# Kernel tuning notes

Hardware: AMD Instinct MI355X
Metric: run time of the kernel (lower is better)

The kernel has to match this reference:

```python
"""Two layers of a hybrid decoder trunk: macaron SwiGLU FFN -> parallel [differential attention | MoBA block-sparse attention] merged by per-channel sigmoid gates -> macaron SwiGLU FFN, all sub-layers with sandwich RMSNorm.

Inputs: x (BATCH, SEQ, D_MODEL) float32; per-layer parameters stacked on a leading DEPTH axis.
Output: (BATCH, SEQ, D_MODEL).
"""
import math
import jax, jax.numpy as jnp
from jax import lax

D_MODEL = 2048
BATCH = 4
SEQ = 4096
DEPTH = 2

DIFF_HEADS = 8
DIFF_HEAD_DIM = 64
DIFF_QK_WIDTH = DIFF_HEADS * 2 * DIFF_HEAD_DIM
DIFF_V_WIDTH = DIFF_HEADS * 2 * DIFF_HEAD_DIM
DIFF_Q_BLOCK = 128
MOBA_HEADS = 8
MOBA_HEAD_DIM = 128
MOBA_WIDTH = MOBA_HEADS * MOBA_HEAD_DIM
MOBA_BLOCK = 256
MOBA_TOPK = 3
MOBA_Q_CHUNK = 32
ROPE_THETA = 500000.0
ROT_FRAC_DIV = 4
D_FF = 5632
N_BRANCHES = 2
IN_WIDTH = 2 * DIFF_QK_WIDTH + DIFF_V_WIDTH + 3 * MOBA_WIDTH + N_BRANCHES * D_MODEL
NORM_EPS = 1e-6
SUBLN_EPS = 1e-5
NEG_INF = -1e30


def rms_norm(x, g, eps=NORM_EPS):
    xf = x.astype(jnp.float32)
    y = xf * lax.rsqrt(jnp.mean(xf * xf, axis=-1, keepdims=True) + eps)
    return (y * g.astype(jnp.float32)).astype(x.dtype)


def rope_tables(seq, head_dim):
    rot = head_dim // ROT_FRAC_DIV
    inv = jnp.power(ROPE_THETA, -jnp.arange(0, rot, 2, dtype=jnp.float32) / rot)
    ang = jnp.arange(seq, dtype=jnp.float32)[:, None] * inv[None, :]
    return jnp.cos(ang), jnp.sin(ang)


def apply_partial_rope(x, cos, sin):
    half = cos.shape[-1]
    rot = 2 * half
    xr, xp = x[..., :rot], x[..., rot:]
    x1, x2 = xr[..., :half], xr[..., half:]
    shape = (1, cos.shape[0]) + (1,) * (x.ndim - 3) + (half,)
    c = cos.reshape(shape).astype(x.dtype)
    s = sin.reshape(shape).astype(x.dtype)
    return jnp.concatenate([x1 * c - x2 * s, x2 * c + x1 * s, xp], axis=-1)


def swiglu(h, w_gu, w_down):
    gu = h @ w_gu
    g, u = gu[..., :D_FF], gu[..., D_FF:]
    return (jax.nn.silu(g) * u) @ w_down


def diff_attention(q, k, v, lq1, lk1, lq2, lk2, subln_g, lambda_init, cos, sin):
    B, S = q.shape[0], q.shape[1]
    q = apply_partial_rope(q, cos, sin)
    k = apply_partial_rope(k, cos, sin)
    f32 = jnp.float32
    lam = (jnp.exp(jnp.sum(lq1.astype(f32) * lk1.astype(f32)))
           - jnp.exp(jnp.sum(lq2.astype(f32) * lk2.astype(f32))) + lambda_init)
    scale = DIFF_HEAD_DIM ** -0.5
    nq = S // DIFF_Q_BLOCK
    qb = q.reshape(B, nq, DIFF_Q_BLOCK, DIFF_HEADS, 2, DIFF_HEAD_DIM).transpose(1, 0, 2, 3, 4, 5)
    starts = jnp.arange(nq, dtype=jnp.int32) * DIFF_Q_BLOCK
    k_pos = jnp.arange(S, dtype=jnp.int32)

    def block(args):
        q_blk, start = args
        s = jnp.einsum('bqhcd,bkhcd->bhcqk', q_blk, k).astype(f32) * scale
        q_pos = start + jnp.arange(DIFF_Q_BLOCK, dtype=jnp.int32)
        s = jnp.where(k_pos[None, :] <= q_pos[:, None], s, NEG_INF)
        p = jax.nn.softmax(s, axis=-1)
        a = p[:, :, 0] - lam * p[:, :, 1]
        return jnp.einsum('bhqk,bkhe->bqhe', a.astype(v.dtype), v)

    o = lax.map(block, (qb, starts))
    o = o.transpose(1, 0, 2, 3, 4).reshape(B, S, DIFF_HEADS, 2 * DIFF_HEAD_DIM)
    o = rms_norm(o, subln_g, SUBLN_EPS) * (1.0 - lambda_init)
    return o.reshape(B, S, DIFF_V_WIDTH)


def moba_attention(q, k, v, cos, sin):
    B, S, H, hd = q.shape
    f32 = jnp.float32
    q = apply_partial_rope(q, cos, sin).transpose(0, 2, 1, 3)
    k = apply_partial_rope(k, cos, sin).transpose(0, 2, 1, 3)
    v = v.transpose(0, 2, 1, 3)
    nb = -(-S // MOBA_BLOCK)
    s_pad = nb * MOBA_BLOCK
    pad = ((0, 0), (0, 0), (0, s_pad - S), (0, 0))
    kp = jnp.pad(k, pad)
    vp = jnp.pad(v, pad)
    kb = kp.reshape(B, H, nb, MOBA_BLOCK, hd)
    vb = vp.reshape(B, H, nb, MOBA_BLOCK, hd)
    k_mean = jnp.mean(kb.astype(f32), axis=3)
    topk = min(MOBA_TOPK, nb)
    scale = hd ** -0.5
    nc = S // MOBA_Q_CHUNK
    qc = q.reshape(B, H, nc, MOBA_Q_CHUNK, hd).transpose(2, 0, 1, 3, 4)
    starts = jnp.arange(nc, dtype=jnp.int32) * MOBA_Q_CHUNK
    blk_ids = jnp.arange(nb, dtype=jnp.int32)
    b_idx = jnp.arange(B)[:, None, None, None]
    h_idx = jnp.arange(H)[None, :, None, None]

    def chunk(args):
        q_c, start = args
        own = start // MOBA_BLOCK
        q_pos = start + jnp.arange(MOBA_Q_CHUNK, dtype=jnp.int32)
        g = jnp.einsum('bhqd,bhnd->bhqn', q_c.astype(f32), k_mean)
        g = jnp.where(blk_ids < own, g, NEG_INF)
        _, sel = lax.top_k(g, topk)
        valid = sel < own
        k_sel = kb[b_idx, h_idx, sel]
        v_sel = vb[b_idx, h_idx, sel]
        s_sel = jnp.einsum('bhqd,bhqrkd->bhqrk', q_c, k_sel).astype(f32) * scale
        s_sel = jnp.where(valid[..., None], s_sel, NEG_INF)
        k_own = lax.dynamic_slice_in_dim(kp, own * MOBA_BLOCK, MOBA_BLOCK, axis=2)
        v_own = lax.dynamic_slice_in_dim(vp, own * MOBA_BLOCK, MOBA_BLOCK, axis=2)
        s_own = jnp.einsum('bhqd,bhkd->bhqk', q_c, k_own).astype(f32) * scale
        own_pos = own * MOBA_BLOCK + jnp.arange(MOBA_BLOCK, dtype=jnp.int32)
        s_own = jnp.where(own_pos[None, :] <= q_pos[:, None], s_own, NEG_INF)
        s_all = jnp.concatenate(
            [s_own, s_sel.reshape(B, H, MOBA_Q_CHUNK, topk * MOBA_BLOCK)], axis=-1)
        p = jax.nn.softmax(s_all, axis=-1).astype(v.dtype)
        p_own = p[..., :MOBA_BLOCK]
        p_sel = p[..., MOBA_BLOCK:].reshape(B, H, MOBA_Q_CHUNK, topk, MOBA_BLOCK)
        return (jnp.einsum('bhqk,bhkd->bhqd', p_own, v_own)
                + jnp.einsum('bhqrk,bhqrkd->bhqd', p_sel, v_sel))

    o = lax.map(chunk, (qc, starts))
    return o.transpose(1, 0, 3, 2, 4).reshape(B, S, H * hd)


def setup_inputs(seed: int = 0) -> dict:
    key = jax.random.key(seed)
    ks = jax.random.split(key, 24)
    f32 = jnp.float32

    def nrm(k, shape, scale):
        return jax.random.normal(k, shape, f32) * scale

    def gain(k, shape):
        return 1.0 + 0.05 * jax.random.normal(k, shape, f32)

    L = DEPTH
    return {
        'x': jax.random.normal(ks[0], (BATCH, SEQ, D_MODEL), f32),
        'ffn1_pre_g': gain(ks[1], (L, D_MODEL)),
        'ffn1_w_gu': nrm(ks[2], (L, D_MODEL, 2 * D_FF), D_MODEL ** -0.5),
        'ffn1_w_down': nrm(ks[3], (L, D_FF, D_MODEL), D_FF ** -0.5),
        'ffn1_post_g': gain(ks[4], (L, D_MODEL)),
        'mix_pre_g': gain(ks[5], (L, D_MODEL)),
        'w_in': nrm(ks[6], (L, D_MODEL, IN_WIDTH), D_MODEL ** -0.5),
        'diff_lq1': nrm(ks[7], (L, DIFF_HEAD_DIM), 0.1),
        'diff_lk1': nrm(ks[8], (L, DIFF_HEAD_DIM), 0.1),
        'diff_lq2': nrm(ks[9], (L, DIFF_HEAD_DIM), 0.1),
        'diff_lk2': nrm(ks[10], (L, DIFF_HEAD_DIM), 0.1),
        'diff_subln_g': gain(ks[11], (L, 2 * DIFF_HEAD_DIM)),
        'w_branch_diff': nrm(ks[12], (L, DIFF_V_WIDTH, D_MODEL), DIFF_V_WIDTH ** -0.5),
        'w_branch_moba': nrm(ks[13], (L, MOBA_WIDTH, D_MODEL), MOBA_WIDTH ** -0.5),
        'w_out': nrm(ks[14], (L, D_MODEL, D_MODEL), D_MODEL ** -0.5),
        'mix_post_g': gain(ks[15], (L, D_MODEL)),
        'ffn2_pre_g': gain(ks[16], (L, D_MODEL)),
        'ffn2_w_gu': nrm(ks[17], (L, D_MODEL, 2 * D_FF), D_MODEL ** -0.5),
        'ffn2_w_down': nrm(ks[18], (L, D_FF, D_MODEL), D_FF ** -0.5),
        'ffn2_post_g': gain(ks[19], (L, D_MODEL)),
    }


def reference(x, ffn1_pre_g, ffn1_w_gu, ffn1_w_down, ffn1_post_g, mix_pre_g, w_in,
              diff_lq1, diff_lk1, diff_lq2, diff_lk2, diff_subln_g,
              w_branch_diff, w_branch_moba, w_out, mix_post_g,
              ffn2_pre_g, ffn2_w_gu, ffn2_w_down, ffn2_post_g):
    B, S, _ = x.shape
    cos_d, sin_d = rope_tables(S, DIFF_HEAD_DIM)
    cos_m, sin_m = rope_tables(S, MOBA_HEAD_DIM)
    o_qa = 0
    o_ka = o_qa + DIFF_QK_WIDTH
    o_va = o_ka + DIFF_QK_WIDTH
    o_qb = o_va + DIFF_V_WIDTH
    o_kb = o_qb + MOBA_WIDTH
    o_vb = o_kb + MOBA_WIDTH
    o_g = o_vb + MOBA_WIDTH
    for l in range(DEPTH):
        lambda_init = 0.8 - 0.6 * math.exp(-0.3 * l)
        h = rms_norm(x, ffn1_pre_g[l])
        x = x + 0.5 * rms_norm(swiglu(h, ffn1_w_gu[l], ffn1_w_down[l]), ffn1_post_g[l])
        h = rms_norm(x, mix_pre_g[l])
        proj = h @ w_in[l]
        qa = proj[..., o_qa:o_ka].reshape(B, S, DIFF_HEADS, 2, DIFF_HEAD_DIM)
        ka = proj[..., o_ka:o_va].reshape(B, S, DIFF_HEADS, 2, DIFF_HEAD_DIM)
        va = proj[..., o_va:o_qb].reshape(B, S, DIFF_HEADS, 2 * DIFF_HEAD_DIM)
        qm = proj[..., o_qb:o_kb].reshape(B, S, MOBA_HEADS, MOBA_HEAD_DIM)
        km = proj[..., o_kb:o_vb].reshape(B, S, MOBA_HEADS, MOBA_HEAD_DIM)
        vm = proj[..., o_vb:o_g].reshape(B, S, MOBA_HEADS, MOBA_HEAD_DIM)
        gate_a = jax.nn.sigmoid(proj[..., o_g:o_g + D_MODEL])
        gate_b = jax.nn.sigmoid(proj[..., o_g + D_MODEL:o_g + 2 * D_MODEL])
        ya = diff_attention(qa, ka, va, diff_lq1[l], diff_lk1[l], diff_lq2[l], diff_lk2[l],
                            diff_subln_g[l], lambda_init, cos_d, sin_d)
        yb = moba_attention(qm, km, vm, cos_m, sin_m)
        merged = gate_a * (ya @ w_branch_diff[l]) + gate_b * (yb @ w_branch_moba[l])
        x = x + rms_norm(merged @ w_out[l], mix_post_g[l])
        h = rms_norm(x, ffn2_pre_g[l])
        x = x + 0.5 * rms_norm(swiglu(h, ffn2_w_gu[l], ffn2_w_down[l]), ffn2_post_g[l])
    return x
```

## Files before the change

kernel.hip:

```cpp
#include <hip/hip_runtime.h>
#include <hip/hip_cooperative_groups.h>
#include <cstdio>
#include <cstdint>
namespace cg = cooperative_groups;

constexpr int DM = 2048, NB = 4, SEQ = 4096, NL = 2, TOK = NB * SEQ;
constexpr int DFF = 5632, INW = 10240, QKVW = 6144, GW = 4096;
constexpr float LOG2E = 1.4426950408889634f;
namespace pg8 {
#define PG8_LAS __attribute__((address_space(3)))
typedef unsigned short bf16_t;
typedef short bf16x8 __attribute__((ext_vector_type(8)));
typedef float f32x4 __attribute__((ext_vector_type(4)));
typedef unsigned u32x4 __attribute__((ext_vector_type(4)));
constexpr int BM = 256, BK = 64, HALF = 128, HTB = HALF * BK * 2  , STAGE_BYTES = 8 * HTB, NXCD = 8, WGM = 8;

__host__ __device__ __forceinline__ int lds_byte(int r, int c) { const int st = (r >> 4) * 2 + (c >> 5), rr = r & 15, cc = c & 31, ob = rr * 64 + cc * 2; return st * 1024 + (ob ^ (((ob >> 9) & 1) << 5)); }
__host__ __device__ __forceinline__ void stage_rc(int b, int& R, int& C) { const int st = b / 1024, sb = b % 1024, swz = sb ^ (((sb >> 9) & 1) << 5); R = (st >> 1) * 16 + swz / 64; C = (st & 1) * 32 + (swz % 64) / 2; }
__host__ __device__ __forceinline__ int perm32(int rho) { const int n = rho >> 4, i = rho & 15; return 8 * (i >> 2) + 4 * n + (i & 3); }

struct Unit { int pm, pn; };
struct Gemm { const bf16_t* A; const bf16_t* Bt; int M, N, K; };

struct StaticOrder {
// ... 18 lines not shown
        const int L = i * G + c; if (L >= nwg) return false;
        const int w = (L % NXCD) * q + L / NXCD;
        const int gid = w / nig, rem = w % nig;
        u.pm = gid * WGM + (rem % WGM); u.pn = rem / WGM; return true;
    }
    __device__ __forceinline__ void a_ready(const Unit&) const {}
    __device__ __forceinline__ void done(const Unit&) const {}
};

typedef float f32x2_cv __attribute__((ext_vector_type(2))); typedef __bf16 bf16x2_cv __attribute__((ext_vector_type(2)));
__device__ __forceinline__ unsigned cvt_pk_bf16(float lo, float hi) { const f32x2_cv v = {lo, hi}; const bf16x2_cv b = __builtin_convertvector(v, bf16x2_cv); return __builtin_bit_cast(unsigned, b); }
typedef unsigned u32x2 __attribute__((ext_vector_type(2)));
__device__ __forceinline__ float bf_lo(unsigned w) { return __uint_as_float(w << 16); }
__device__ __forceinline__ float bf_hi(unsigned w) { return __uint_as_float(w & 0xffff0000u); }
__device__ __forceinline__ float fast_sigmoid(float v) { return __builtin_amdgcn_rcpf(1.0f + __builtin_amdgcn_exp2f(-v * 1.4426950408889634f)); }

struct EpiStore {
    static constexpr bool PERM = true, AFTER_DRAIN = false;
    bf16_t* O; int ldc;
    __device__ __forceinline__ void operator()(const f32x4 (&acc)[2][2][4][2], const Unit& u, int wr, int wc, int fr, int fq) const {
        const int row0 = u.pm * BM + wr * 64 + fr, col0 = u.pn * BM + wc * 32 + 8 * fq;
#pragma unroll
        for (int ai = 0; ai < 2; ++ai)
#pragma unroll
            for (int m = 0; m < 4; ++m) { bf16_t* rowp = O + (size_t)(row0 + ai * HALF + m * 16) * ldc + col0;
#pragma unroll
                for (int bj = 0; bj < 2; ++bj) { const f32x4 v0 = acc[ai][bj][m][0], v1 = acc[ai][bj][m][1];
                    u32x4 w; w.x = cvt_pk_bf16(v0[0], v0[1]); w.y = cvt_pk_bf16(v0[2], v0[3]); w.z = cvt_pk_bf16(v1[0], v1[1]); w.w = cvt_pk_bf16(v1[2], v1[3]);
                    *(u32x4*)(rowp + bj * HALF) = w; } }
    }
};
struct EpiSwiglu {
    static constexpr bool PERM = true, AFTER_DRAIN = false;
    bf16_t* O; int ldc; const float* rstd;
    __device__ __forceinline__ void operator()(const f32x4 (&acc)[2][2][4][2], const Unit& u, int wr, int wc, int fr, int fq) const {
        const int row0 = u.pm * BM + wr * 64 + fr, col0 = u.pn * HALF + wc * 32 + 8 * fq;
#pragma unroll
        for (int ai = 0; ai < 2; ++ai)
#pragma unroll
            for (int m = 0; m < 4; ++m) { bf16_t* rowp = O + (size_t)(row0 + ai * HALF + m * 16) * ldc + col0;
                const float rs_ = rstd[row0 + ai * HALF + m * 16];
                float r[8];
#pragma unroll
                for (int n = 0; n < 2; ++n)
#pragma unroll
                    for (int j = 0; j < 4; ++j) { const float g = acc[ai][0][m][n][j] * rs_, up = acc[ai][1][m][n][j] * rs_; r[n * 4 + j] = g * up * fast_sigmoid(g); }
                u32x4 w; w.x = cvt_pk_bf16(r[0], r[1]); w.y = cvt_pk_bf16(r[2], r[3]); w.z = cvt_pk_bf16(r[4], r[5]); w.w = cvt_pk_bf16(r[6], r[7]);
                *(u32x4*)rowp = w; }
    }
};
struct EpiProj {
    static constexpr bool PERM = true, AFTER_DRAIN = false;
    bf16_t* QKV; bf16_t* G; const float* csd; const float* csm;
    const float* rstd; bf16_t* VT; float* kmean;
    __device__ __forceinline__ void operator()(const f32x4 (&acc)[2][2][4][2], const Unit& u, int wr, int wc, int fr, int fq) const {
        const int colt = u.pn * BM;
        const int row0 = u.pm * BM + wr * 64 + fr;
        const int region = colt < 2048 ? 0 : colt < 3072 ? 1 : colt < 5120 ? 2 : colt < 6144 ? 1 : 3;
        const float qs = colt < 1024 ? 0.125f * LOG2E : (colt >= 3072 && colt < 4096) ? 0.08838834764831845f * LOG2E : 1.0f;
        const bool kmt = colt >= 4096 && colt < 5120;
        float ksum[2][8];
#pragma unroll
        for (int bj = 0; bj < 2; ++bj)
#pragma unroll
            for (int e = 0; e < 8; ++e) ksum[bj][e] = 0.f;
#pragma unroll
        for (int ai = 0; ai < 2; ++ai)
#pragma unroll
            for (int m = 0; m < 4; ++m) {
                const int row = row0 + ai * HALF + m * 16; const int pos = row & (SEQ - 1);
                const float rs_ = rstd[row];
#pragma unroll
                for (int bj = 0; bj < 2; ++bj) {
                    float v[8];
#pragma unroll
                    for (int n = 0; n < 2; ++n)
#pragma unroll
                        for (int j = 0; j < 4; ++j) v[n * 4 + j] = acc[ai][bj][m][n][j] * rs_;
                    if (region == 0) {
                        if ((wc & 1) == 0) {
                            float pr[8];
#pragma unroll
                            for (int e = 0; e < 8; ++e) pr[e] = __shfl_xor(v[e], 16);
                            if (fq < 2) {
                                const f32x4* cp = (const f32x4*)(csd + pos * 16);
                                const f32x4 c0 = cp[0], c1 = cp[1], s0 = cp[2], s1 = cp[3];
                                const float cs[8] = {c0[0], c0[1], c0[2], c0[3], c1[0], c1[1], c1[2], c1[3]};
                                const float sn[8] = {s0[0], s0[1], s0[2], s0[3], s1[0], s1[1], s1[2], s1[3]};
                                const float sg = fq == 0 ? -1.f : 1.f;
#pragma unroll
                                for (int e = 0; e < 8; ++e) v[e] = v[e] * cs[e] + sg * pr[e] * sn[e];
                            }
                        }
#pragma unroll
                        for (int e = 0; e < 8; ++e) v[e] *= qs;
                    } else if (region == 2) {
                        if (wc == 0) {
                            float pr[8];
#pragma unroll
                            for (int e = 0; e < 8; ++e) pr[e] = __shfl_xor(v[e], 32);
                            const f32x4* cp = (const f32x4*)(csm + pos * 32 + (fq & 1) * 8);
                            const f32x4 c0 = cp[0], c1 = cp[1], s0 = cp[4], s1 = cp[5];
                            const float cs[8] = {c0[0], c0[1], c0[2], c0[3], c1[0], c1[1], c1[2], c1[3]};
                            const float sn[8] = {s0[0], s0[1], s0[2], s0[3], s1[0], s1[1], s1[2], s1[3]};
                            const float sg = fq < 2 ? -1.f : 1.f;
#pragma unroll
                            for (int e = 0; e < 8; ++e) v[e] = v[e] * cs[e] + sg * pr[e] * sn[e];
                        }
#pragma unroll
                        for (int e = 0; e < 8; ++e) v[e] *= qs;
                        if (kmt) {
// ... 199 lines not shown
    }
    PG8_WAIT_V(0);
    if constexpr (!ALIGN_EPI) { if (wr == 0) PG8_BAR; }
    PG8_BAR;
    if constexpr (Epi::AFTER_DRAIN) { E.fused(acc, cur, wr, wc, fr, fq, lds, wid, lane); S.done(cur); }
#undef PG8_SA
#undef PG8_SB
#undef PG8_STAGE
#undef PG8_LDA
#undef PG8_LDB
#undef PG8_MMA
#undef PG8_WAIT_V
#undef PG8_WAIT_L
#undef PG8_BAR
#undef PG8_SCHED
}
}
namespace att {
#define LAS __attribute__((address_space(3)))
typedef unsigned short bf16_t;
typedef short bf16x8 __attribute__((ext_vector_type(8)));
typedef short s16x4 __attribute__((ext_vector_type(4)));
typedef float f32x16 __attribute__((ext_vector_type(16)));
typedef float f32x4 __attribute__((ext_vector_type(4)));
typedef unsigned u32x4 __attribute__((ext_vector_type(4)));
typedef unsigned u32x2 __attribute__((ext_vector_type(2)));
typedef float f32x2 __attribute__((ext_vector_type(2)));
constexpr int KP = 272, VP = 144, KBYTES = 64 * KP, VBYTES = 128 * VP, VRING = 2 * KBYTES, STAGE_ALL = 2 * KBYTES + 3 * VBYTES;
constexpr int OFF_SC = STAGE_ALL;
constexpr int OFF_KM = OFF_SC + 16384;
constexpr int OFF_RM = OFF_KM + 8192;
constexpr int OFF_TL = OFF_RM + 1024;
constexpr float NEG = -1e30f;
__device__ __forceinline__ int crow(int r, int hi) { return (r & 3) + 8 * (r >> 2) + 4 * hi; }
typedef __bf16 bf16x2_cv __attribute__((ext_vector_type(2)));
__device__ __forceinline__ unsigned pk2(float lo, float hi) { const f32x2 v = {lo, hi}; const bf16x2_cv b = __builtin_convertvector(v, bf16x2_cv); return __builtin_bit_cast(unsigned, b); }
__device__ __forceinline__ bf16x8 pack8(const f32x16& p, int b) {
    u32x4 w; w.x = pk2(p[b], p[b + 1]); w.y = pk2(p[b + 2], p[b + 3]); w.z = pk2(p[b + 4], p[b + 5]); w.w = pk2(p[b + 6], p[b + 7]);
    return __builtin_bit_cast(bf16x8, w);
}

template <int MODE>
__device__ __forceinline__ void attn_unit(LAS unsigned char* lds, const bf16_t* __restrict__ QKV, const bf16_t* __restrict__ VT, const float* __restrict__ kmean,
                                          bf16_t* __restrict__ Y, int b, int h, int qb, float lam, float oscale, const float* __restrict__ subg) {
    int tid_ = threadIdx.x; asm volatile("" : "+v"(tid_));
    const int tid = tid_, lane = tid & 63, r32 = lane & 31, hi = lane >> 5;
    const int wid = __builtin_amdgcn_readfirstlane(tid >> 6);
    constexpr int QROWS = MODE ? 256 : 128, NDK = MODE ? 8 : 4;
    const int slab = MODE ? wid : (wid >> 1), cmap = MODE ? 0 : (wid & 1);
    const int q0 = qb * QROWS, qpos = q0 + slab * 32 + r32;
    const size_t tokbase = (size_t)b * SEQ;
    const int qcol = MODE ? (3072 + h * 128) : (h * 128 + cmap * 64);
    const int kcol = MODE ? (4096 + h * 128) : (1024 + h * 128);
    const int koff = MODE ? 0 : cmap * 64;
    const bf16_t* VTb = VT + (size_t)(MODE * 32 + b * 8 + h) * 128 * SEQ;
    LAS int* tl = (LAS int*)(lds + OFF_TL);
    unsigned mymask = 0; int ntiles;
    if (MODE == 1) {
        LAS float* km = (LAS float*)(lds + OFF_KM); LAS float* sc = (LAS float*)(lds + OFF_SC); LAS unsigned* rm = (LAS unsigned*)(lds + OFF_RM);
        ((LAS f32x4*)km)[tid] = ((const f32x4*)(kmean + (size_t)(b * 8 + h) * 16 * 128))[tid];
        if (tid == 0) tl[65] = 0;
        __syncthreads();
        {
            const int q = tid >> 1, part = tid & 1;
            float a[8];
#pragma unroll
// ... 152 lines not shown
    int vso = 0, kso = 0; \
    _Pragma("unroll 1") \
    for (int i = 0; i < ntiles; ++i) { \
          const int kvt = TILE_AT(i); \
          LSTORE(kr0, kr1, vr0, vr1, kso, vso); \
          TILE_BARRIER(); \
          GLOAD(kr0, kr1, vr0, vr1, TILE_AT(i + 1 < ntiles ? i + 1 : ntiles - 1)); \
          STEP(kvt, kso, vso); \
          kso ^= KBYTES; vso = (vso == 2 * VBYTES) ? 0 : vso + VBYTES; \
    } } while (0)
    GLOAD(kr0, kr1, vr0, vr1, TILE_AT(0));
    if (trailing) {
        TILE_LOOP(STEP_TRAIL);
        if (actp) { PV_HALF(vsp, 0, pa0, pb0); PV_HALF(vsp, 2, pa1, pb1); }
    } else {
        TILE_LOOP(STEP_LEAD);
    }
#undef TILE_LOOP
#undef STEP_LEAD
#undef STEP_TRAIL
#undef PV_HALF
#undef SOFTMAX_HALF
#undef SOFTMAX_FULL
#undef QK_TILE
#undef SCHED_FENCE
#undef MX3
#undef TILE_BARRIER
#undef TILE_AT
#undef GLOAD
#undef LSTORE
    l += __shfl_xor(l, 32);
    const float inv = 1.0f / l;
    if (MODE == 1) {
        bf16_t* yp = Y + (tokbase + qpos) * 1024 + h * 128 + 4 * hi;
#pragma unroll
        for (int bl = 0; bl < 4; ++bl)
#pragma unroll
            for (int g = 0; g < 4; ++g) {
                u32x2 w; w.x = pk2(o[bl][4 * g] * inv, o[bl][4 * g + 1] * inv); w.y = pk2(o[bl][4 * g + 2] * inv, o[bl][4 * g + 3] * inv);
                *(u32x2*)(yp + bl * 32 + 8 * g) = w;
            }
        __syncthreads();
    } else {
        __syncthreads();
        LAS float* cb = (LAS float*)lds + (slab * 32 + r32) * 132 + 4 * hi;
        if (cmap == 1) {
#pragma unroll
            for (int bl = 0; bl < 4; ++bl)
#pragma unroll
                for (int g = 0; g < 4; ++g)
                    *(LAS f32x4*)(cb + bl * 32 + 8 * g) = (f32x4){o[bl][4 * g] * inv, o[bl][4 * g + 1] * inv, o[bl][4 * g + 2] * inv, o[bl][4 * g + 3] * inv};
        }
        __syncthreads();
        if (cmap == 0) {
            float ss = 0.f;
#pragma unroll
            for (int bl = 0; bl < 4; ++bl)
#pragma unroll
                for (int g = 0; g < 4; ++g) {
                    const f32x4 o2 = *(const LAS f32x4*)(cb + bl * 32 + 8 * g);
#pragma unroll
                    for (int e = 0; e < 4; ++e) { const float v = o[bl][4 * g + e] * inv - lam * o2[e]; o[bl][4 * g + e] = v; ss += v * v; }
                }
            ss += __shfl_xor(ss, 32);
            const float rs = rsqrtf(ss * (1.0f / 128.0f) + 1e-5f) * oscale;
            bf16_t* yp = Y + (tokbase + qpos) * 1024 + h * 128 + 4 * hi;
#pragma unroll
            for (int bl = 0; bl < 4; ++bl)
#pragma unroll
                for (int g = 0; g < 4; ++g) {
                    const f32x4 gg = *(const f32x4*)(subg + bl * 32 + 8 * g + 4 * hi);
                    u32x2 w; w.x = pk2(o[bl][4 * g] * rs * gg[0], o[bl][4 * g + 1] * rs * gg[1]); w.y = pk2(o[bl][4 * g + 2] * rs * gg[2], o[bl][4 * g + 3] * rs * gg[3]);
                    *(u32x2*)(yp + bl * 32 + 8 * g) = w;
                }
        }
        __syncthreads();
    }
}
#undef LAS
}

#define LAS __attribute__((address_space(3)))
typedef unsigned short bf16;
typedef unsigned v4u __attribute__((ext_vector_type(4)));
typedef unsigned v2u __attribute__((ext_vector_type(2)));
typedef float f32x4 __attribute__((ext_vector_type(4)));
constexpr int NWAVES = 8, NTHR = 512;
constexpr int LDS_BYTES = 147456;
constexpr size_t MiB = 1u << 20;
constexpr size_t WS_BAR = 65536;
constexpr int LDS_BARST = 131072 + 64;
constexpr size_t WS_RSTD = 3 * MiB;
constexpr size_t WS_CSD = 1 * MiB, WS_CSM = WS_CSD + 4096 * 16 * 4, WS_KMEAN = 2 * MiB;
constexpr size_t WS_WGU1 = 4 * MiB, WS_WDN1 = 48 * MiB, WS_WGU2 = 70 * MiB, WS_WDN2 = 114 * MiB, WS_WIN = 136 * MiB, WS_WBD = 176 * MiB, WS_WBM = 180 * MiB, WS_WO = 184 * MiB;
constexpr size_t WS_H = 192 * MiB, WS_YZ = 256 * MiB, WS_R1 = 320 * MiB  , WS_GATE = WS_R1 + 192 * MiB;
constexpr size_t WS_VT = 640 * MiB, WS_MRG = 704 * MiB, WS_YA = 768 * MiB, WS_YB = 800 * MiB, WS_END = 832 * MiB;

struct Params { const float* in[20]; float* out; unsigned char* ws; int ph_lo, ph_hi; };
enum { I_X = 0, I_F1PRE, I_F1GU, I_F1DN, I_F1POST, I_MIXPRE, I_WIN, I_LQ1, I_LK1, I_LQ2, I_LK2, I_SUBG, I_WBD, I_WBM, I_WO, I_MIXPOST, I_F2PRE, I_F2GU, I_F2DN, I_F2POST };

__device__ __forceinline__ unsigned f2bf(float f) { unsigned u = __builtin_bit_cast(unsigned, f); return (u + 0x7fffu + ((u >> 16) & 1u)) >> 16; }
__device__ __forceinline__ unsigned pk2(float lo, float hi) { return f2bf(lo) | (f2bf(hi) << 16); }
__device__ __forceinline__ float wave_sum(float v) {
#pragma unroll
    for (int o = 1; o < 64; o <<= 1) v += __shfl_xor(v, o);
    return v;
}
struct ConvItem { const float* W; bf16* WT; int K, N, item, gu; const float* gf; };
__device__ __forceinline__ void conv_load(const ConvItem& c, float (&wv)[32], int lane) {
    const int nblk = c.N / 32, kb = c.item / nblk, nb = c.item % nblk, k0 = 64 * kb, n0 = 32 * nb;
    const float* p = c.W + (size_t)(k0 + (lane >> 5)) * c.N + n0 + (lane & 31);
#pragma unroll
    for (int i = 0; i < 32; ++i) wv[i] = __builtin_nontemporal_load(p + (size_t)(2 * i) * c.N);
    if (c.gf) { const float* gp = c.gf + k0 + (lane >> 5);
#pragma unroll
        for (int i = 0; i < 32; ++i) wv[i] *= gp[2 * i]; }
}
__device__ __forceinline__ void conv_store(const ConvItem& c, const float (&wv)[32], LAS float* scr, int lane) {
    const int nblk = c.N / 32, kb = c.item / nblk, nb = c.item % nblk, k0 = 64 * kb, n0 = 32 * nb;
    int r0 = n0;
    if (c.gu) { const int up = n0 >= DFF ? 1 : 0, nn = n0 - up * DFF; r0 = (nn >> 7) * 256 + up * 128 + (nn & 127); }
#pragma unroll
    for (int i = 0; i < 32; ++i) scr[(2 * i + (lane >> 5)) * 33 + (lane & 31)] = wv[i];
    asm volatile("s_waitcnt lgkmcnt(0)" ::: "memory");
    const int cc = lane & 7;
#pragma unroll
    for (int j = 0; j < 4; ++j) { const int n = (lane >> 3) + 8 * j; const LAS float* sp = scr + (8 * cc) * 33 + n;
        v4u o; o.x = pk2(sp[0 * 33], sp[1 * 33]); o.y = pk2(sp[2 * 33], sp[3 * 33]); o.z = pk2(sp[4 * 33], sp[5 * 33]); o.w = pk2(sp[6 * 33], sp[7 * 33]);
        *(v4u*)(c.WT + (size_t)(r0 + n) * c.K + k0 + 8 * cc) = o; }
    asm volatile("s_waitcnt lgkmcnt(0)" ::: "memory");
}
typedef const __attribute__((address_space(4))) Params* KP;
__device__ __forceinline__ ConvItem conv_item(KP Pp, int layer, int it) {
    unsigned char* ws = Pp->ws;
    constexpr int I_GU = (DM / 64) * (2 * DFF / 32), I_DN = (DFF / 64) * (DM / 32), I_IN = (DM / 64) * (INW / 32), I_BR = (1024 / 64) * (DM / 32);
    const size_t lgu = (size_t)layer * DM * 2 * DFF, ldn = (size_t)layer * DFF * DM;
    int r = it;
    if (r < I_GU) return ConvItem{Pp->in[I_F1GU] + lgu, (bf16*)(ws + WS_WGU1), DM, 2 * DFF, r, 1, Pp->in[I_F1PRE] + layer * DM}; r -= I_GU;
    if (r < I_GU) return ConvItem{Pp->in[I_F2GU] + lgu, (bf16*)(ws + WS_WGU2), DM, 2 * DFF, r, 1, Pp->in[I_F2PRE] + layer * DM}; r -= I_GU;
    if (r < I_DN) return ConvItem{Pp->in[I_F1DN] + ldn, (bf16*)(ws + WS_WDN1), DFF, DM, r, 0, nullptr}; r -= I_DN;
    if (r < I_DN) return ConvItem{Pp->in[I_F2DN] + ldn, (bf16*)(ws + WS_WDN2), DFF, DM, r, 0, nullptr}; r -= I_DN;
    if (r < I_IN) return ConvItem{Pp->in[I_WIN] + (size_t)layer * DM * INW, (bf16*)(ws + WS_WIN), DM, INW, r, 0, Pp->in[I_MIXPRE] + layer * DM}; r -= I_IN;
    if (r < I_BR) return ConvItem{Pp->in[I_WBD] + (size_t)layer * 1024 * DM, (bf16*)(ws + WS_WBD), 1024, DM, r, 0, nullptr}; r -= I_BR;
    if (r < I_BR) return ConvItem{Pp->in[I_WBM] + (size_t)layer * 1024 * DM, (bf16*)(ws + WS_WBM), 1024, DM, r, 0, nullptr}; r -= I_BR;
    return ConvItem{Pp->in[I_WO] + (size_t)layer * DM * DM, (bf16*)(ws + WS_WO), DM, DM, r, 0, nullptr};
}
__device__ __forceinline__ void convert_weights(KP Pp, int layer, LAS unsigned char* lds, int gw, int ngw, int wave, int lane) {
    LAS float* scr = (LAS float*)(lds + wave * 16384);
    constexpr int I_GU = (DM / 64) * (2 * DFF / 32), I_DN = (DFF / 64) * (DM / 32), I_IN = (DM / 64) * (INW / 32), I_BR = (1024 / 64) * (DM / 32), I_OUT = (DM / 64) * (DM / 32);
    constexpr int NIT = 2 * I_GU + 2 * I_DN + I_IN + 2 * I_BR + I_OUT;
    for (int it = gw; it < NIT; it += 2 * ngw) {
        const bool two = it + ngw < NIT;
        const ConvItem a = conv_item(Pp, layer, it), b = conv_item(Pp, layer, two ? it + ngw : it);
        float wa[32], wb[32];
        conv_load(a, wa, lane); conv_load(b, wb, lane);
        conv_store(a, wa, scr, lane);
        if (two) conv_store(b, wb, scr, lane);
    }
}
template <bool XIN_BF, bool XOUT_BF>
__device__ __forceinline__ void ew_rows(const void* xsrc, void* xdst, bf16* xb2, const bf16* y, float scale, const float* gpost, float* rout, int gw, int ngw, int lane) {
    constexpr int NR = XIN_BF ? 4 : 2;
    for (int row0 = gw; row0 < TOK; row0 += NR * ngw) {
        v2u xb[XIN_BF ? NR : 1][8]; f32x4 xf[XIN_BF ? 1 : NR][8]; v2u yb[NR][8];
#pragma unroll
        for (int r = 0; r < NR; ++r) { const int row = (row0 + r * ngw < TOK) ? row0 + r * ngw : row0;
            if (XIN_BF) { const v2u* xr = (const v2u*)((const bf16*)xsrc + (size_t)row * DM) + lane;
#pragma unroll
                for (int j = 0; j < 8; ++j) xb[XIN_BF ? r : 0][j] = xr[64 * j];
            } else { const f32x4* xr = (const f32x4*)((const float*)xsrc + (size_t)row * DM) + lane;
#pragma unroll
                for (int j = 0; j < 8; ++j) xf[XIN_BF ? 0 : r][j] = xr[64 * j]; }
            if (y) { const v2u* yr = (const v2u*)(y + (size_t)row * DM) + lane;
#pragma unroll
                for (int j = 0; j < 8; ++j) yb[r][j] = yr[64 * j]; }
        }
        asm volatile("" ::: "memory");
#pragma unroll
        for (int r = 0; r < NR; ++r) { const int row = row0 + r * ngw; if (row >= TOK) break;
            f32x4 xv[8];
#pragma unroll
            for (int j = 0; j < 8; ++j) { if (XIN_BF) { const v2u w = xb[XIN_BF ? r : 0][j]; xv[j] = (f32x4){__uint_as_float(w.x << 16), __uint_as_float(w.x & 0xffff0000u), __uint_as_float(w.y << 16), __uint_as_float(w.y & 0xffff0000u)}; } else xv[j] = xf[XIN_BF ? 0 : r][j]; }
            if (y) {
                f32x4 yv[8]; float ss = 0.f;
#pragma unroll
                for (int j = 0; j < 8; ++j) { const v2u w = yb[r][j]; yv[j] = (f32x4){__uint_as_float(w.x << 16), __uint_as_float(w.x & 0xffff0000u), __uint_as_float(w.y << 16), __uint_as_float(w.y & 0xffff0000u)};
                    ss += (yv[j].x * yv[j].x + yv[j].y * yv[j].y) + (yv[j].z * yv[j].z + yv[j].w * yv[j].w); }
                const float rs = rsqrtf(wave_sum(ss) * (1.0f / DM) + 1e-6f) * scale;
#pragma unroll
                for (int j = 0; j < 8; ++j) { const f32x4 g = ((const f32x4*)gpost)[lane + 64 * j]; xv[j] = xv[j] + yv[j] * g * rs; }
            }
            if (xdst) {
                if (XOUT_BF) { v2u* xo = (v2u*)((bf16*)xdst + (size_t)row * DM) + lane;
#pragma unroll
                    for (int j = 0; j < 8; ++j) xo[64 * j] = (v2u){pk2(xv[j].x, xv[j].y), pk2(xv[j].z, xv[j].w)};
                } else { f32x4* xo = (f32x4*)((float*)xdst + (size_t)row * DM) + lane;
#pragma unroll
                    for (int j = 0; j < 8; ++j) xo[64 * j] = xv[j]; }
            }
            if (xb2) { v2u* xo = (v2u*)(xb2 + (size_t)row * DM) + lane;
#pragma unroll
                for (int j = 0; j < 8; ++j) xo[64 * j] = (v2u){pk2(xv[j].x, xv[j].y), pk2(xv[j].z, xv[j].w)}; }
            if (rout) {
                float s2 = 0.f;
#pragma unroll
                for (int j = 0; j < 8; ++j) s2 += (xv[j].x * xv[j].x + xv[j].y * xv[j].y) + (xv[j].z * xv[j].z + xv[j].w * xv[j].w);
                const float rs2 = rsqrtf(wave_sum(s2) * (1.0f / DM) + 1e-6f);
                if (lane == 0) rout[row] = rs2;
            }
        }
    }
}
__device__ __forceinline__ void build_tables(unsigned char* ws, int gtid, int ngt) {
    float* csd = (float*)(ws + WS_CSD); float* csm = (float*)(ws + WS_CSM);
    for (int i = gtid; i < SEQ * 24; i += ngt) {
        const int pos = i / 24, k = i % 24;
        const bool dd = k < 8; const int kk = dd ? k : k - 8;
        const float inv = __builtin_amdgcn_exp2f(-(float)kk * (dd ? 0.125f : 0.0625f) * 18.931568569324174f);
        const float ang = (float)pos * inv;
        float rev = ang * 0.15915494309189535f; rev = rev - __builtin_floorf(rev);
        const float c = __builtin_amdgcn_cosf(rev), sn = __builtin_amdgcn_sinf(rev);
        if (dd) { csd[pos * 16 + kk] = c; csd[pos * 16 + 8 + kk] = sn; } else { csm[pos * 32 + kk] = c; csm[pos * 32 + 16 + kk] = sn; }
    }
}
__device__ __forceinline__ void prep_phase(unsigned char* ws, LAS unsigned char* lds, int tid, int bx, int G) {
    const bf16* QKV = (const bf16*)(ws + WS_R1); bf16* VT = (bf16*)(ws + WS_VT); float* kmean = (float*)(ws + WS_KMEAN);
    for (int it = bx; it < 4096; it += G) {
        const int st = it & 63, hh = (it >> 6) & 7, b = (it >> 9) & 3, vt = it >> 11;
        const int s0 = st * 64, vcol = (vt ? 5120 : 2048) + hh * 128;
#pragma unroll
        for (int i = 0; i < 2; ++i) { const int id = tid + 512 * i, row = id >> 4, c = id & 15;
            const v4u w = *(const v4u*)(QKV + ((size_t)b * SEQ + s0 + row) * QKVW + vcol + c * 8);
            LAS unsigned* d = (LAS unsigned*)(lds + row * 260 + c * 16); d[0] = w.x; d[1] = w.y; d[2] = w.z; d[3] = w.w; }
        __syncthreads();
        { const int d = tid >> 2, sq = tid & 3; unsigned short e[16];
#pragma unroll
          for (int i = 0; i < 16; ++i) e[i] = *(const LAS unsigned short*)(lds + (16 * sq + i) * 260 + d * 2);
          v4u w0, w1;
          w0.x = e[0] | ((unsigned)e[1] << 16); w0.y = e[2] | ((unsigned)e[3] << 16); w0.z = e[4] | ((unsigned)e[5] << 16); w0.w = e[6] | ((unsigned)e[7] << 16);
          w1.x = e[8] | ((unsigned)e[9] << 16); w1.y = e[10] | ((unsigned)e[11] << 16); w1.z = e[12] | ((unsigned)e[13] << 16); w1.w = e[14] | ((unsigned)e[15] << 16);
          bf16* dst = VT + ((size_t)(vt * 32 + b * 8 + hh) * 128 + d) * SEQ + s0 + 16 * sq;
// ... 83 lines not shown
        } else {
            XB_SPIN(xb_ld(&bar[XB_XGEN(b.x)]) == gen, bar);
            __builtin_amdgcn_fence(__ATOMIC_ACQUIRE, "agent");
            asm volatile("s_waitcnt vmcnt(0)" ::: "memory");
        }
    }
    __syncthreads();
}

__global__ void __launch_bounds__(NTHR, 2) fwd_kernel(Params P) {
    extern __shared__ __attribute__((aligned(16))) unsigned char lds_raw[];
    LAS unsigned char* lds = (LAS unsigned char*)lds_raw;
    cg::grid_group grid = cg::this_grid();
    if (threadIdx.x < 2) ((LAS unsigned*)(lds + LDS_BARST))[threadIdx.x] = 0u;
    __syncthreads();
    int ph_lo, ph_hi;
    { KP k0 = (KP)__builtin_amdgcn_kernarg_segment_ptr(); ph_lo = k0->ph_lo; ph_hi = k0->ph_hi; }
#pragma unroll 1
    for (int ph = ph_lo; ph < ph_hi; ++ph) {
        KP Pp = (KP)__builtin_amdgcn_kernarg_segment_ptr(); asm volatile("" : "+s"(Pp));
        int tid_ = threadIdx.x; asm volatile("" : "+v"(tid_));
        int G = gridDim.x, bx = blockIdx.x; asm volatile("" : "+s"(G), "+s"(bx));
        unsigned char* ws = Pp->ws;
        bf16* H = (bf16*)(ws + WS_H); bf16* YZ = (bf16*)(ws + WS_YZ); bf16* ACT = (bf16*)(ws + WS_R1); bf16* QKV = (bf16*)(ws + WS_R1); bf16* GATE = (bf16*)(ws + WS_GATE);
        bf16* VT = (bf16*)(ws + WS_VT); bf16* MRG = (bf16*)(ws + WS_MRG); bf16* YA = (bf16*)(ws + WS_YA); bf16* YB = (bf16*)(ws + WS_YB);

        const int tid = tid_, lane = tid & 63, wave = __builtin_amdgcn_readfirstlane(tid >> 6);
        const int gw = bx * NWAVES + wave, ngw = G * NWAVES;
        if (ph >= 1 && (ph - 1) % 12 == 4) continue;
        if (ph == 0) {
            if (bx == 0) for (int w = tid; w < XCD_BAR_WORDS; w += NTHR) ((unsigned*)(ws + WS_BAR))[w] = 0u;
            build_tables(ws, bx * NTHR + tid, G * NTHR);
            convert_weights(Pp, 0, lds, gw, ngw, wave, lane);
            ew_rows<false, true>(Pp->in[I_X], nullptr, (bf16*)Pp->out, nullptr, 0.f, nullptr, (float*)(ws + WS_RSTD), gw, ngw, lane);
        } else {
            const int l = (ph - 1) / 12, k = (ph - 1) % 12;
#ifndef NO_GU
            if (k == 0 || k == 9) {
                pg8::Gemm g{(const bf16*)Pp->out, (const bf16*)(ws + (k == 0 ? WS_WGU1 : WS_WGU2)), TOK, 2 * DFF, DM};
                pg8::StaticOrderT<2 * DFF> S; S.init(TOK, 2 * DFF, G, bx);
                pg8::EpiSwiglu E{ACT, DFF, (const float*)(ws + WS_RSTD)};
                pg8::gemm_phase<pg8::EpiSwiglu, pg8::StaticOrderT<2 * DFF>, true, true>(lds, g, S, E);
            } else
#endif
#ifndef NO_ST
            if (k == 1 || k == 10) {
                pg8::Gemm g{ACT, (const bf16*)(ws + (k == 1 ? WS_WDN1 : WS_WDN2)), TOK, DM, DFF};
                pg8::StaticOrderT<DM> S; S.init(TOK, DM, G, bx);
                pg8::EpiStore E{YZ, DM};
                pg8::gemm_phase<pg8::EpiStore, pg8::StaticOrderT<DM>, true, true>(lds, g, S, E);
            } else if (k == 7) {
                pg8::Gemm g{MRG, (const bf16*)(ws + WS_WO), TOK, DM, DM};
                pg8::StaticOrderT<DM> S; S.init(TOK, DM, G, bx);
                pg8::EpiStore E{YZ, DM};
                pg8::gemm_phase<pg8::EpiStore, pg8::StaticOrderT<DM>, true, true>(lds, g, S, E);
            } else
#endif
#ifndef NO_EW
            if (k == 2 || k == 8 || k == 11) {
                const float* gpost = Pp->in[k == 2 ? I_F1POST : k == 8 ? I_MIXPOST : I_F2POST] + l * DM;
                const float* gpre = k == 2 ? Pp->in[I_MIXPRE] + l * DM : k == 8 ? Pp->in[I_F2PRE] + l * DM : Pp->in[I_F1PRE] + (l + 1) * DM;
                const bool last = (k == 11 && l + 1 == NL);
                if (k == 2 && bx == 0) for (int w = tid; w < NB * 8 * 16 * 128; w += NTHR) ((float*)(ws + WS_KMEAN))[w] = 0.f;
                const float sc = k == 8 ? 1.0f : 0.5f;
                bf16* XB = (bf16*)Pp->out; float* XF = (float*)(ws + WS_GATE);
                float* RS = (float*)(ws + WS_RSTD);
                if (k == 2 && l == 0) ew_rows<false, true>(Pp->in[I_X], XB, nullptr, YZ, sc, gpost, RS, gw, ngw, lane);
                else if (last) ew_rows<false, false>(XF, Pp->out, nullptr, YZ, sc, gpost, nullptr, gw, ngw, lane);
                else if (k == 8 && l + 1 == NL) ew_rows<true, false>(XB, XF, XB, YZ, sc, gpost, RS, gw, ngw, lane);
                else ew_rows<true, true>(XB, XB, nullptr, YZ, sc, gpost, RS, gw, ngw, lane);
                if (k == 11 && !last) convert_weights(Pp, l + 1, lds, gw, ngw, wave, lane);
            } else
#endif
#ifndef NO_PROJ
            if (k == 3) {
                pg8::Gemm g{(const bf16*)Pp->out, (const bf16*)(ws + WS_WIN), TOK, INW, DM};
                pg8::StaticOrderT<INW> S; S.init(TOK, INW, G, bx);
                pg8::EpiProj E{QKV, GATE, (const float*)(ws + WS_CSD), (const float*)(ws + WS_CSM), (const float*)(ws + WS_RSTD), VT, (float*)(ws + WS_KMEAN)};
                pg8::gemm_phase<pg8::EpiProj, pg8::StaticOrderT<INW>, true, true>(lds, g, S, E);
            } else
#endif
#ifndef NO_PREP
            if (k == 4) {
                prep_phase(ws, lds, tid, bx, G);
            } else
#endif
#ifndef NO_ATT
            if (k == 5) {
                const float linit = l == 0 ? 0.2f : 0.35550906759f;
                const float d1 = wave_sum(Pp->in[I_LQ1][l * 64 + lane] * Pp->in[I_LK1][l * 64 + lane]);
                const float d2 = wave_sum(Pp->in[I_LQ2][l * 64 + lane] * Pp->in[I_LK2][l * 64 + lane]);
                const float lam = __builtin_amdgcn_exp2f(d1 * LOG2E) - __builtin_amdgcn_exp2f(d2 * LOG2E) + linit;
                const int vcu = (G % 8 == 0) ? (bx % 8) * (G / 8) + bx / 8 : bx;
#ifndef REP_ATT
#define REP_ATT 1
#endif
                for (int rep = 0; rep < REP_ATT; ++rep)
                for (int u = vcu; u < 256; u += G) {
                    const int bh = u >> 3, s = u & 7, b = bh >> 3, hh = bh & 7;
                    att::attn_unit<1>(lds, QKV, VT, (const float*)(ws + WS_KMEAN), YB, b, hh, s, 0.f, 0.f, nullptr);
                    att::attn_unit<1>(lds, QKV, VT, (const float*)(ws + WS_KMEAN), YB, b, hh, 15 - s, 0.f, 0.f, nullptr);
#pragma unroll 1
                    for (int i = 0; i < 4; ++i) {
                        const int qb = i == 0 ? s : i == 1 ? 15 - s : i == 2 ? 16 + s : 31 - s;
                        att::attn_unit<0>(lds, QKV, VT, nullptr, YA, b, hh, qb, lam, 1.0f - linit, Pp->in[I_SUBG] + l * 128);
                    }
                }
            } else
#endif
#ifndef NO_BR
            if (k == 6) {
// ... 37 lines not shown
```

Baseline: 7.237 ms.

## Materialize normalized activations in row pass; stage attention outputs through LDS

The elementwise residual pass now writes the fully pre-normalized bf16 activation H (x*rstd*g_pre) for the next GEMM. Previously the pre-norm gain was folded into converted weights and rstd was applied in the GEMM epilogues, so the per-row rstd loads and multiplies in the SwiGLU and projection epilogues go away, along with the gain scaling during weight conversion. This costs one extra bf16 TOKxDM write per row pass. Separately, both attention output paths stage bf16 results in LDS and flush them as coalesced 16-byte row stores instead of scattered 8-byte global writes, at the cost of an extra barrier.

```diff
diff --git a/kernel.hip b/kernel.hip
--- a/kernel.hip
+++ b/kernel.hip
@@ -74,19 +74,18 @@
 };
 struct EpiSwiglu {
     static constexpr bool PERM = true, AFTER_DRAIN = false;
-    bf16_t* O; int ldc; const float* rstd;
+    bf16_t* O; int ldc;
     __device__ __forceinline__ void operator()(const f32x4 (&acc)[2][2][4][2], const Unit& u, int wr, int wc, int fr, int fq) const {
         const int row0 = u.pm * BM + wr * 64 + fr, col0 = u.pn * HALF + wc * 32 + 8 * fq;
 #pragma unroll
         for (int ai = 0; ai < 2; ++ai)
 #pragma unroll
             for (int m = 0; m < 4; ++m) { bf16_t* rowp = O + (size_t)(row0 + ai * HALF + m * 16) * ldc + col0;
-                const float rs_ = rstd[row0 + ai * HALF + m * 16];
                 float r[8];
 #pragma unroll
                 for (int n = 0; n < 2; ++n)
 #pragma unroll
-                    for (int j = 0; j < 4; ++j) { const float g = acc[ai][0][m][n][j] * rs_, up = acc[ai][1][m][n][j] * rs_; r[n * 4 + j] = g * up * fast_sigmoid(g); }
+                    for (int j = 0; j < 4; ++j) { const float g = acc[ai][0][m][n][j], up = acc[ai][1][m][n][j]; r[n * 4 + j] = g * up * fast_sigmoid(g); }
                 u32x4 w; w.x = cvt_pk_bf16(r[0], r[1]); w.y = cvt_pk_bf16(r[2], r[3]); w.z = cvt_pk_bf16(r[4], r[5]); w.w = cvt_pk_bf16(r[6], r[7]);
                 *(u32x4*)rowp = w; }
     }
@@ -94,7 +93,7 @@
 struct EpiProj {
     static constexpr bool PERM = true, AFTER_DRAIN = false;
     bf16_t* QKV; bf16_t* G; const float* csd; const float* csm;
-    const float* rstd; bf16_t* VT; float* kmean;
+    bf16_t* VT; float* kmean;
     __device__ __forceinline__ void operator()(const f32x4 (&acc)[2][2][4][2], const Unit& u, int wr, int wc, int fr, int fq) const {
         const int colt = u.pn * BM;
         const int row0 = u.pm * BM + wr * 64 + fr;
@@ -111,14 +110,13 @@
 #pragma unroll
             for (int m = 0; m < 4; ++m) {
                 const int row = row0 + ai * HALF + m * 16; const int pos = row & (SEQ - 1);
-                const float rs_ = rstd[row];
 #pragma unroll
                 for (int bj = 0; bj < 2; ++bj) {
                     float v[8];
 #pragma unroll
                     for (int n = 0; n < 2; ++n)
 #pragma unroll
-                        for (int j = 0; j < 4; ++j) v[n * 4 + j] = acc[ai][bj][m][n][j] * rs_;
+                        for (int j = 0; j < 4; ++j) v[n * 4 + j] = acc[ai][bj][m][n][j];
                     if (region == 0) {
                         if ((wc & 1) == 0) {
                             float pr[8];
@@ -384,6 +382,9 @@
 constexpr int OFF_RM = OFF_KM + 8192;
 constexpr int OFF_TL = OFF_RM + 1024;
 constexpr float NEG = -1e30f;
+constexpr int OSTG_PITCH = 272, OSTG_BYTES = 32 * OSTG_PITCH;
+#define OSTG_FLUSH(stg_, ybase_) do { _Pragma("unroll") for (int i_ = 0; i_ < 8; ++i_) { const int row_ = i_ * 4 + (lane >> 4), ch_ = lane & 15; \
+        const u32x4 v_ = *(const LAS u32x4*)((stg_) + row_ * OSTG_PITCH + ch_ * 16); *(u32x4*)((ybase_) + (size_t)row_ * 1024 + ch_ * 8) = v_; } } while (0)
 __device__ __forceinline__ int crow(int r, int hi) { return (r & 3) + 8 * (r >> 2) + 4 * hi; }
 typedef __bf16 bf16x2_cv __attribute__((ext_vector_type(2)));
 __device__ __forceinline__ unsigned pk2(float lo, float hi) { const f32x2 v = {lo, hi}; const bf16x2_cv b = __builtin_convertvector(v, bf16x2_cv); return __builtin_bit_cast(unsigned, b); }
@@ -602,14 +603,18 @@
     l += __shfl_xor(l, 32);
     const float inv = 1.0f / l;
     if (MODE == 1) {
-        bf16_t* yp = Y + (tokbase + qpos) * 1024 + h * 128 + 4 * hi;
-#pragma unroll
-        for (int bl = 0; bl < 4; ++bl)
+        __syncthreads();
+        LAS unsigned char* stg = lds + wid * OSTG_BYTES;
+        { LAS unsigned char* wp = stg + r32 * OSTG_PITCH + 8 * hi;
+#pragma unroll
+          for (int bl = 0; bl < 4; ++bl)
 #pragma unroll
             for (int g = 0; g < 4; ++g) {
                 u32x2 w; w.x = pk2(o[bl][4 * g] * inv, o[bl][4 * g + 1] * inv); w.y = pk2(o[bl][4 * g + 2] * inv, o[bl][4 * g + 3] * inv);
-                *(u32x2*)(yp + bl * 32 + 8 * g) = w;
-            }
+                *(LAS u32x2*)(wp + (bl * 32 + 8 * g) * 2) = w;
+            } }
+        asm volatile("s_waitcnt lgkmcnt(0)" ::: "memory");
+        OSTG_FLUSH(stg, Y + (tokbase + q0 + slab * 32) * 1024 + h * 128);
         __syncthreads();
     } else {
         __syncthreads();
@@ -634,15 +639,18 @@
                 }
             ss += __shfl_xor(ss, 32);
             const float rs = rsqrtf(ss * (1.0f / 128.0f) + 1e-5f) * oscale;
-            bf16_t* yp = Y + (tokbase + qpos) * 1024 + h * 128 + 4 * hi;
-#pragma unroll
-            for (int bl = 0; bl < 4; ++bl)
+            LAS unsigned char* stg = lds + 67584 + slab * OSTG_BYTES;
+            { LAS unsigned char* wp = stg + r32 * OSTG_PITCH + 8 * hi;
+#pragma unroll
+              for (int bl = 0; bl < 4; ++bl)
 #pragma unroll
                 for (int g = 0; g < 4; ++g) {
                     const f32x4 gg = *(const f32x4*)(subg + bl * 32 + 8 * g + 4 * hi);
                     u32x2 w; w.x = pk2(o[bl][4 * g] * rs * gg[0], o[bl][4 * g + 1] * rs * gg[1]); w.y = pk2(o[bl][4 * g + 2] * rs * gg[2], o[bl][4 * g + 3] * rs * gg[3]);
-                    *(u32x2*)(yp + bl * 32 + 8 * g) = w;
-                }
+                    *(LAS u32x2*)(wp + (bl * 32 + 8 * g) * 2) = w;
+                } }
+            asm volatile("s_waitcnt lgkmcnt(0)" ::: "memory");
+            OSTG_FLUSH(stg, Y + (tokbase + q0 + slab * 32) * 1024 + h * 128);
         }
         __syncthreads();
     }
@@ -660,7 +668,6 @@
 constexpr size_t MiB = 1u << 20;
 constexpr size_t WS_BAR = 65536;
 constexpr int LDS_BARST = 131072 + 64;
-constexpr size_t WS_RSTD = 3 * MiB;
 constexpr size_t WS_CSD = 1 * MiB, WS_CSM = WS_CSD + 4096 * 16 * 4, WS_KMEAN = 2 * MiB;
 constexpr size_t WS_WGU1 = 4 * MiB, WS_WDN1 = 48 * MiB, WS_WGU2 = 70 * MiB, WS_WDN2 = 114 * MiB, WS_WIN = 136 * MiB, WS_WBD = 176 * MiB, WS_WBM = 180 * MiB, WS_WO = 184 * MiB;
 constexpr size_t WS_H = 192 * MiB, WS_YZ = 256 * MiB, WS_R1 = 320 * MiB  , WS_GATE = WS_R1 + 192 * MiB;
@@ -676,15 +683,12 @@
     for (int o = 1; o < 64; o <<= 1) v += __shfl_xor(v, o);
     return v;
 }
-struct ConvItem { const float* W; bf16* WT; int K, N, item, gu; const float* gf; };
+struct ConvItem { const float* W; bf16* WT; int K, N, item, gu; };
 __device__ __forceinline__ void conv_load(const ConvItem& c, float (&wv)[32], int lane) {
     const int nblk = c.N / 32, kb = c.item / nblk, nb = c.item % nblk, k0 = 64 * kb, n0 = 32 * nb;
     const float* p = c.W + (size_t)(k0 + (lane >> 5)) * c.N + n0 + (lane & 31);
 #pragma unroll
     for (int i = 0; i < 32; ++i) wv[i] = __builtin_nontemporal_load(p + (size_t)(2 * i) * c.N);
-    if (c.gf) { const float* gp = c.gf + k0 + (lane >> 5);
-#pragma unroll
-        for (int i = 0; i < 32; ++i) wv[i] *= gp[2 * i]; }
 }
 __device__ __forceinline__ void conv_store(const ConvItem& c, const float (&wv)[32], LAS float* scr, int lane) {
     const int nblk = c.N / 32, kb = c.item / nblk, nb = c.item % nblk, k0 = 64 * kb, n0 = 32 * nb;
@@ -706,14 +710,14 @@
     constexpr int I_GU = (DM / 64) * (2 * DFF / 32), I_DN = (DFF / 64) * (DM / 32), I_IN = (DM / 64) * (INW / 32), I_BR = (1024 / 64) * (DM / 32);
     const size_t lgu = (size_t)layer * DM * 2 * DFF, ldn = (size_t)layer * DFF * DM;
     int r = it;
-    if (r < I_GU) return ConvItem{Pp->in[I_F1GU] + lgu, (bf16*)(ws + WS_WGU1), DM, 2 * DFF, r, 1, Pp->in[I_F1PRE] + layer * DM}; r -= I_GU;
-    if (r < I_GU) return ConvItem{Pp->in[I_F2GU] + lgu, (bf16*)(ws + WS_WGU2), DM, 2 * DFF, r, 1, Pp->in[I_F2PRE] + layer * DM}; r -= I_GU;
-    if (r < I_DN) return ConvItem{Pp->in[I_F1DN] + ldn, (bf16*)(ws + WS_WDN1), DFF, DM, r, 0, nullptr}; r -= I_DN;
-    if (r < I_DN) return ConvItem{Pp->in[I_F2DN] + ldn, (bf16*)(ws + WS_WDN2), DFF, DM, r, 0, nullptr}; r -= I_DN;
-    if (r < I_IN) return ConvItem{Pp->in[I_WIN] + (size_t)layer * DM * INW, (bf16*)(ws + WS_WIN), DM, INW, r, 0, Pp->in[I_MIXPRE] + layer * DM}; r -= I_IN;
-    if (r < I_BR) return ConvItem{Pp->in[I_WBD] + (size_t)layer * 1024 * DM, (bf16*)(ws + WS_WBD), 1024, DM, r, 0, nullptr}; r -= I_BR;
-    if (r < I_BR) return ConvItem{Pp->in[I_WBM] + (size_t)layer * 1024 * DM, (bf16*)(ws + WS_WBM), 1024, DM, r, 0, nullptr}; r -= I_BR;
-    return ConvItem{Pp->in[I_WO] + (size_t)layer * DM * DM, (bf16*)(ws + WS_WO), DM, DM, r, 0, nullptr};
+    if (r < I_GU) return ConvItem{Pp->in[I_F1GU] + lgu, (bf16*)(ws + WS_WGU1), DM, 2 * DFF, r, 1}; r -= I_GU;
+    if (r < I_GU) return ConvItem{Pp->in[I_F2GU] + lgu, (bf16*)(ws + WS_WGU2), DM, 2 * DFF, r, 1}; r -= I_GU;
+    if (r < I_DN) return ConvItem{Pp->in[I_F1DN] + ldn, (bf16*)(ws + WS_WDN1), DFF, DM, r, 0}; r -= I_DN;
+    if (r < I_DN) return ConvItem{Pp->in[I_F2DN] + ldn, (bf16*)(ws + WS_WDN2), DFF, DM, r, 0}; r -= I_DN;
+    if (r < I_IN) return ConvItem{Pp->in[I_WIN] + (size_t)layer * DM * INW, (bf16*)(ws + WS_WIN), DM, INW, r, 0}; r -= I_IN;
+    if (r < I_BR) return ConvItem{Pp->in[I_WBD] + (size_t)layer * 1024 * DM, (bf16*)(ws + WS_WBD), 1024, DM, r, 0}; r -= I_BR;
+    if (r < I_BR) return ConvItem{Pp->in[I_WBM] + (size_t)layer * 1024 * DM, (bf16*)(ws + WS_WBM), 1024, DM, r, 0}; r -= I_BR;
+    return ConvItem{Pp->in[I_WO] + (size_t)layer * DM * DM, (bf16*)(ws + WS_WO), DM, DM, r, 0};
 }
 __device__ __forceinline__ void convert_weights(KP Pp, int layer, LAS unsigned char* lds, int gw, int ngw, int wave, int lane) {
     LAS float* scr = (LAS float*)(lds + wave * 16384);
@@ -729,7 +733,7 @@
     }
 }
 template <bool XIN_BF, bool XOUT_BF>
-__device__ __forceinline__ void ew_rows(const void* xsrc, void* xdst, bf16* xb2, const bf16* y, float scale, const float* gpost, float* rout, int gw, int ngw, int lane) {
+__device__ __forceinline__ void ew_rows(const void* xsrc, void* xdst, const bf16* y, float scale, const float* gpost, const float* gpre, bf16* hout, int gw, int ngw, int lane) {
     constexpr int NR = XIN_BF ? 4 : 2;
     for (int row0 = gw; row0 < TOK; row0 += NR * ngw) {
         v2u xb[XIN_BF ? NR : 1][8]; f32x4 xf[XIN_BF ? 1 : NR][8]; v2u yb[NR][8];
@@ -759,8 +763,6 @@
                 const float rs = rsqrtf(wave_sum(ss) * (1.0f / DM) + 1e-6f) * scale;
 #pragma unroll
                 for (int j = 0; j < 8; ++j) { const f32x4 g = ((const f32x4*)gpost)[lane + 64 * j]; xv[j] = xv[j] + yv[j] * g * rs; }
-            }
-            if (xdst) {
                 if (XOUT_BF) { v2u* xo = (v2u*)((bf16*)xdst + (size_t)row * DM) + lane;
 #pragma unroll
                     for (int j = 0; j < 8; ++j) xo[64 * j] = (v2u){pk2(xv[j].x, xv[j].y), pk2(xv[j].z, xv[j].w)};
@@ -768,15 +770,14 @@
 #pragma unroll
                     for (int j = 0; j < 8; ++j) xo[64 * j] = xv[j]; }
             }
-            if (xb2) { v2u* xo = (v2u*)(xb2 + (size_t)row * DM) + lane;
-#pragma unroll
-                for (int j = 0; j < 8; ++j) xo[64 * j] = (v2u){pk2(xv[j].x, xv[j].y), pk2(xv[j].z, xv[j].w)}; }
-            if (rout) {
+            if (hout) {
                 float s2 = 0.f;
 #pragma unroll
                 for (int j = 0; j < 8; ++j) s2 += (xv[j].x * xv[j].x + xv[j].y * xv[j].y) + (xv[j].z * xv[j].z + xv[j].w * xv[j].w);
                 const float rs2 = rsqrtf(wave_sum(s2) * (1.0f / DM) + 1e-6f);
-                if (lane == 0) rout[row] = rs2;
+                v2u* ho = (v2u*)(hout + (size_t)row * DM) + lane;
+#pragma unroll
+                for (int j = 0; j < 8; ++j) { const f32x4 g = ((const f32x4*)gpre)[lane + 64 * j]; const f32x4 t = xv[j] * g * rs2; ho[64 * j] = (v2u){pk2(t.x, t.y), pk2(t.z, t.w)}; }
             }
         }
     }
@@ -926,14 +927,14 @@
             if (bx == 0) for (int w = tid; w < XCD_BAR_WORDS; w += NTHR) ((unsigned*)(ws + WS_BAR))[w] = 0u;
             build_tables(ws, bx * NTHR + tid, G * NTHR);
             convert_weights(Pp, 0, lds, gw, ngw, wave, lane);
-            ew_rows<false, true>(Pp->in[I_X], nullptr, (bf16*)Pp->out, nullptr, 0.f, nullptr, (float*)(ws + WS_RSTD), gw, ngw, lane);
+            ew_rows<false, false>(Pp->in[I_X], nullptr, nullptr, 0.f, nullptr, Pp->in[I_F1PRE], H, gw, ngw, lane);
         } else {
             const int l = (ph - 1) / 12, k = (ph - 1) % 12;
 #ifndef NO_GU
             if (k == 0 || k == 9) {
-                pg8::Gemm g{(const bf16*)Pp->out, (const bf16*)(ws + (k == 0 ? WS_WGU1 : WS_WGU2)), TOK, 2 * DFF, DM};
+                pg8::Gemm g{H, (const bf16*)(ws + (k == 0 ? WS_WGU1 : WS_WGU2)), TOK, 2 * DFF, DM};
                 pg8::StaticOrderT<2 * DFF> S; S.init(TOK, 2 * DFF, G, bx);
-                pg8::EpiSwiglu E{ACT, DFF, (const float*)(ws + WS_RSTD)};
+                pg8::EpiSwiglu E{ACT, DFF};
                 pg8::gemm_phase<pg8::EpiSwiglu, pg8::StaticOrderT<2 * DFF>, true, true>(lds, g, S, E);
             } else
 #endif
@@ -958,19 +959,18 @@
                 if (k == 2 && bx == 0) for (int w = tid; w < NB * 8 * 16 * 128; w += NTHR) ((float*)(ws + WS_KMEAN))[w] = 0.f;
                 const float sc = k == 8 ? 1.0f : 0.5f;
                 bf16* XB = (bf16*)Pp->out; float* XF = (float*)(ws + WS_GATE);
-                float* RS = (float*)(ws + WS_RSTD);
-                if (k == 2 && l == 0) ew_rows<false, true>(Pp->in[I_X], XB, nullptr, YZ, sc, gpost, RS, gw, ngw, lane);
-                else if (last) ew_rows<false, false>(XF, Pp->out, nullptr, YZ, sc, gpost, nullptr, gw, ngw, lane);
-                else if (k == 8 && l + 1 == NL) ew_rows<true, false>(XB, XF, XB, YZ, sc, gpost, RS, gw, ngw, lane);
-                else ew_rows<true, true>(XB, XB, nullptr, YZ, sc, gpost, RS, gw, ngw, lane);
+                if (k == 2 && l == 0) ew_rows<false, true>(Pp->in[I_X], XB, YZ, sc, gpost, gpre, H, gw, ngw, lane);
+                else if (last) ew_rows<false, false>(XF, Pp->out, YZ, sc, gpost, gpre, nullptr, gw, ngw, lane);
+                else if (k == 8 && l + 1 == NL) ew_rows<true, false>(XB, XF, YZ, sc, gpost, gpre, H, gw, ngw, lane);
+                else ew_rows<true, true>(XB, XB, YZ, sc, gpost, gpre, H, gw, ngw, lane);
                 if (k == 11 && !last) convert_weights(Pp, l + 1, lds, gw, ngw, wave, lane);
             } else
 #endif
 #ifndef NO_PROJ
             if (k == 3) {
-                pg8::Gemm g{(const bf16*)Pp->out, (const bf16*)(ws + WS_WIN), TOK, INW, DM};
+                pg8::Gemm g{H, (const bf16*)(ws + WS_WIN), TOK, INW, DM};
                 pg8::StaticOrderT<INW> S; S.init(TOK, INW, G, bx);
-                pg8::EpiProj E{QKV, GATE, (const float*)(ws + WS_CSD), (const float*)(ws + WS_CSM), (const float*)(ws + WS_RSTD), VT, (float*)(ws + WS_KMEAN)};
+                pg8::EpiProj E{QKV, GATE, (const float*)(ws + WS_CSD), (const float*)(ws + WS_CSM), VT, (float*)(ws + WS_KMEAN)};
                 pg8::gemm_phase<pg8::EpiProj, pg8::StaticOrderT<INW>, true, true>(lds, g, S, E);
             } else
 #endif
```

New measurement: 7.164 ms, median of 2. Within noise of the previous version (-1.0%).
